# Kernel optimization log

Measured on AMD Instinct MI355X. Metric: run time of the kernel, lower is better.

## Reference

```python
"""Hybrid YOCO-style decoder trunk: mLSTM self-decoder layer(s) followed by
differential-attention cross-decoder layer(s) that all read ONE shared K/V.

Each layer (sandwich RMSNorm around every sub-layer):
  x += 0.5 * post(SwiGLU_1(pre(x)))          macaron half-step FFN
  x +=       post(Mixer(pre(x)))             mLSTM (A layers) / diff-attn (B layers)
  x += 0.5 * post(SwiGLU_2(pre(x)))          macaron half-step FFN
  x +=       post((p[i] W_ple) * sigmoid(pre(x) W_gate))   per-layer input embedding
After the last A layer: shared K/V = RMSNorm(x) W_kv, used by every B layer.

Inputs:  x (BATCH, SEQ, D_MODEL) f32, p (DEPTH, BATCH, SEQ, 256) f32, weights.
Output:  (BATCH, SEQ, D_MODEL).
"""
import math
import jax
import jax.numpy as jnp
from jax import lax

D_MODEL = 1024
BATCH = 4
SEQ = 8192
DEPTH = 2

N_A_LAYERS = DEPTH // 2
N_B_LAYERS = DEPTH - N_A_LAYERS
PLE_DIM = 256
D_FF = 2816
EPS = 1e-6
N_SUBNORMS = 8

MLSTM_HEADS = 4
MLSTM_DV = D_MODEL // MLSTM_HEADS
MLSTM_DK = MLSTM_DV // 2
MLSTM_CHUNK = 128
MLSTM_QK_W = MLSTM_HEADS * MLSTM_DK
MLSTM_IN = 2 * MLSTM_QK_W + 2 * D_MODEL + 2 * MLSTM_HEADS

DIFF_HEAD_DIM = 64
DIFF_HEADS = D_MODEL // (2 * DIFF_HEAD_DIM)
Q_BLOCK = 128


def rms_norm(x, g):
    xf = x.astype(jnp.float32)
    y = xf * lax.rsqrt(jnp.mean(xf * xf, axis=-1, keepdims=True) + EPS)
    return (y * g.astype(jnp.float32)).astype(x.dtype)


def swiglu(x, w_in, w_out):
    gate, up = jnp.split(x @ w_in, 2, axis=-1)
    return (jax.nn.silu(gate) * up) @ w_out


def mlstm_chunkwise(q, k, v, log_i, log_f):
    """Stabilised chunkwise-parallel mLSTM.
    q,k: (B,H,S,DK); v: (B,H,S,DV); log_i, log_f: (B,H,S). Returns (B,H,S,DV) f32."""
    B, H, S, DK = q.shape
    DV = v.shape[-1]
    L = MLSTM_CHUNK
    NC = S // L
    q, k, v = (t.astype(jnp.float32) for t in (q, k, v))

    def chunks(t):
        return jnp.moveaxis(t.reshape(B, H, NC, L, *t.shape[3:]), 2, 0)

    xs = tuple(chunks(t) for t in (q, k, v, log_i, log_f))
    causal = jnp.tril(jnp.ones((L, L), dtype=bool))

    def step(carry, inp):
        C, n, m = carry
        qj, kj, vj, li, lf = inp
        b = jnp.cumsum(lf, axis=-1)
        d = b[..., :, None] - b[..., None, :] + li[..., None, :]
        d = jnp.where(causal, d, -jnp.inf)
        inter = b + m[..., None]
        m_t = jnp.maximum(inter, jnp.max(d, axis=-1))
        w = jnp.exp(d - m_t[..., None])
        s_inter = jnp.exp(inter - m_t)
        qk = jnp.einsum('bhtd,bhsd->bhts', qj, kj) * w
        num = (jnp.einsum('bhts,bhsv->bhtv', qk, vj)
               + s_inter[..., None] * jnp.einsum('bhtd,bhdv->bhtv', qj, C))
        den = jnp.sum(qk, axis=-1) + s_inter * jnp.einsum('bhtd,bhd->bht', qj, n)
        h = num / jnp.maximum(jnp.abs(den), jnp.exp(-m_t))[..., None]
        bL = b[..., -1]
        g = bL[..., None] - b + li
        m_new = jnp.maximum(bL + m, jnp.max(g, axis=-1))
        sc = jnp.exp(g - m_new[..., None])
        decay = jnp.exp(bL + m - m_new)
        C_new = decay[..., None, None] * C + jnp.einsum('bhs,bhsd,bhsv->bhdv', sc, kj, vj)
        n_new = decay[..., None] * n + jnp.einsum('bhs,bhsd->bhd', sc, kj)
        return (C_new, n_new, m_new), h

    init = (jnp.zeros((B, H, DK, DV), jnp.float32),
            jnp.zeros((B, H, DK), jnp.float32),
            jnp.full((B, H), -jnp.inf, jnp.float32))
    _, hs = lax.scan(step, init, xs)
    return jnp.moveaxis(hs, 0, 2).reshape(B, H, S, DV)


def mlstm_mixer(x, w_in, b_gates, head_norm, w_out):
    B, S, _ = x.shape
    proj = x @ w_in
    q, k, v, o, gates = jnp.split(
        proj, [MLSTM_QK_W, 2 * MLSTM_QK_W, 2 * MLSTM_QK_W + D_MODEL,
               2 * MLSTM_QK_W + 2 * D_MODEL], axis=-1)

    def heads(t, d):
        return t.reshape(B, S, MLSTM_HEADS, d).transpose(0, 2, 1, 3)

    q = heads(q, MLSTM_DK)
    k = heads(k, MLSTM_DK) * (MLSTM_DK ** -0.5)
    v = heads(v, MLSTM_DV)
    gates = gates.astype(jnp.float32) + b_gates.astype(jnp.float32)
    log_i = gates[..., :MLSTM_HEADS].transpose(0, 2, 1)
    log_f = jax.nn.log_sigmoid(gates[..., MLSTM_HEADS:]).transpose(0, 2, 1)
    h = mlstm_chunkwise(q, k, v, log_i, log_f)
    h = rms_norm(h, head_norm[:, None, :])
    h = h.transpose(0, 2, 1, 3).reshape(B, S, D_MODEL).astype(x.dtype)
    return (jax.nn.sigmoid(o) * h) @ w_out


def shared_kv(x, kv_norm, w_kv):
    """K: (B, 2*DIFF_HEADS, S, DH); V: (B, DIFF_HEADS, S, 2*DH)."""
    B, S, _ = x.shape
    kv = rms_norm(x, kv_norm) @ w_kv
    k, v = jnp.split(kv, 2, axis=-1)
    k = k.reshape(B, S, 2 * DIFF_HEADS, DIFF_HEAD_DIM).transpose(0, 2, 1, 3)
    v = v.reshape(B, S, DIFF_HEADS, 2 * DIFF_HEAD_DIM).transpose(0, 2, 1, 3)
    return k, v


def diff_attention(x, k_sh, v_sh, w_q, lam_vecs, subln, w_out, lam_init):
    B, S, _ = x.shape
    H, DH = DIFF_HEADS, DIFF_HEAD_DIM
    q = (x @ w_q).reshape(B, S, 2 * H, DH).transpose(0, 2, 1, 3) * (DH ** -0.5)
    lv = lam_vecs.astype(jnp.float32)
    lam = jnp.exp(jnp.sum(lv[0] * lv[1])) - jnp.exp(jnp.sum(lv[2] * lv[3])) + lam_init
    nb = S // Q_BLOCK
    qb = jnp.moveaxis(q.reshape(B, 2 * H, nb, Q_BLOCK, DH), 2, 0)
    key_pos = jnp.arange(S)

    def block(args):
        qi, start = args
        s = jnp.einsum('bhqd,bhkd->bhqk', qi, k_sh).astype(jnp.float32)
        qpos = start + jnp.arange(Q_BLOCK)
        s = jnp.where(key_pos[None, :] <= qpos[:, None], s, -jnp.inf)
        a = jax.nn.softmax(s, axis=-1).reshape(B, H, 2, Q_BLOCK, S)
        diff = a[:, :, 0] - lam * a[:, :, 1]
        return jnp.einsum('bhqk,bhkv->bhqv', diff.astype(v_sh.dtype), v_sh)

    o = lax.map(block, (qb, jnp.arange(nb) * Q_BLOCK))
    o = o.transpose(1, 2, 0, 3, 4).reshape(B, H, S, 2 * DH)
    o = rms_norm(o, subln) * (1.0 - lam_init)
    o = o.transpose(0, 2, 1, 3).reshape(B, S, D_MODEL).astype(x.dtype)
    return o @ w_out


def setup_inputs(seed: int = 0) -> dict:
    key = jax.random.key(seed)
    ks = jax.random.split(key, 20)
    f32 = jnp.float32

    def nrm(k, shape, fan_in):
        return jax.random.normal(k, shape, f32) * (fan_in ** -0.5)

    def gain(k, shape):
        return 1.0 + 0.05 * jax.random.normal(k, shape, f32)

    f_bias = jnp.linspace(3.0, 6.0, MLSTM_HEADS, dtype=f32)
    b_gates = jnp.concatenate(
        [0.1 * jax.random.normal(ks[8], (N_A_LAYERS, MLSTM_HEADS), f32),
         f_bias[None, :] + 0.1 * jax.random.normal(ks[9], (N_A_LAYERS, MLSTM_HEADS), f32)], axis=-1)
    return {
        "x": jax.random.normal(ks[0], (BATCH, SEQ, D_MODEL), f32),
        "p": jax.random.normal(ks[1], (DEPTH, BATCH, SEQ, PLE_DIM), f32),
        "norm_g": gain(ks[2], (DEPTH, N_SUBNORMS, D_MODEL)),
        "w_ffn_in": nrm(ks[3], (DEPTH, 2, D_MODEL, 2 * D_FF), D_MODEL),
        "w_ffn_out": nrm(ks[4], (DEPTH, 2, D_FF, D_MODEL), D_FF),
        "w_ple_proj": nrm(ks[5], (DEPTH, PLE_DIM, D_MODEL), PLE_DIM),
        "w_ple_gate": nrm(ks[6], (DEPTH, D_MODEL, D_MODEL), D_MODEL),
        "mlstm_w_in": nrm(ks[7], (N_A_LAYERS, D_MODEL, MLSTM_IN), D_MODEL),
        "mlstm_b_gates": b_gates,
        "mlstm_head_norm": gain(ks[10], (N_A_LAYERS, MLSTM_HEADS, MLSTM_DV)),
        "mlstm_w_out": nrm(ks[11], (N_A_LAYERS, D_MODEL, D_MODEL), D_MODEL),
        "kv_norm": gain(ks[12], (D_MODEL,)),
        "w_kv": nrm(ks[13], (D_MODEL, 2 * D_MODEL), D_MODEL),
        "diff_w_q": nrm(ks[14], (N_B_LAYERS, D_MODEL, D_MODEL), D_MODEL),
        "diff_lambda": 0.1 * jax.random.normal(ks[15], (N_B_LAYERS, 4, DIFF_HEAD_DIM), f32),
        "diff_subln": gain(ks[16], (N_B_LAYERS, 2 * DIFF_HEAD_DIM)),
        "diff_w_out": nrm(ks[17], (N_B_LAYERS, D_MODEL, D_MODEL), D_MODEL),
    }


def reference(x, p, norm_g, w_ffn_in, w_ffn_out, w_ple_proj, w_ple_gate,
              mlstm_w_in, mlstm_b_gates, mlstm_head_norm, mlstm_w_out,
              kv_norm, w_kv, diff_w_q, diff_lambda, diff_subln, diff_w_out):
    k_sh = None
    v_sh = None
    for layer in range(DEPTH):
        g = norm_g[layer]
        h = swiglu(rms_norm(x, g[0]), w_ffn_in[layer, 0], w_ffn_out[layer, 0])
        x = x + 0.5 * rms_norm(h, g[1])
        h = rms_norm(x, g[2])
        if layer < N_A_LAYERS:
            h = mlstm_mixer(h, mlstm_w_in[layer], mlstm_b_gates[layer],
                            mlstm_head_norm[layer], mlstm_w_out[layer])
        else:
            j = layer - N_A_LAYERS
            lam_init = 0.8 - 0.6 * math.exp(-0.3 * layer)
            h = diff_attention(h, k_sh, v_sh, diff_w_q[j], diff_lambda[j],
                               diff_subln[j], diff_w_out[j], lam_init)
        x = x + rms_norm(h, g[3])
        h = swiglu(rms_norm(x, g[4]), w_ffn_in[layer, 1], w_ffn_out[layer, 1])
        x = x + 0.5 * rms_norm(h, g[5])
        gate = jax.nn.sigmoid(rms_norm(x, g[6]) @ w_ple_gate[layer])
        e = p[layer].astype(x.dtype) @ w_ple_proj[layer]
        x = x + rms_norm(e * gate, g[7])
        if layer == N_A_LAYERS - 1:
            k_sh, v_sh = shared_kv(x, kv_norm, w_kv)
    return x
```

## Files before the change

### kernel.hip

```cpp
#include <hip/hip_runtime.h>
#include <cstdio>
#include <cstdint>
namespace pg8 {
#define PG8_LAS __attribute__((address_space(3)))
typedef unsigned short bf16_t;
typedef short bf16x8 __attribute__((ext_vector_type(8)));
typedef float f32x4 __attribute__((ext_vector_type(4)));
typedef unsigned u32x4 __attribute__((ext_vector_type(4)));
constexpr int BM = 256, BK = 64, HALF = 128, HTB = HALF * BK * 2  , STAGE_BYTES = 8 * HTB, NXCD = 8, WGM = 8;

__host__ __device__ __forceinline__ int lds_byte(int r, int c) { const int st = (r >> 4) * 2 + (c >> 5), rr = r & 15, cc = c & 31, ob = rr * 64 + cc * 2; return st * 1024 + (ob ^ (((ob >> 9) & 1) << 5)); }
__host__ __device__ __forceinline__ void stage_rc(int b, int& R, int& C) { const int st = b / 1024, sb = b % 1024, swz = sb ^ (((sb >> 9) & 1) << 5); R = (st >> 1) * 16 + swz / 64; C = (st & 1) * 32 + (swz % 64) / 2; }
__host__ __device__ __forceinline__ int perm32(int rho) { const int n = rho >> 4, i = rho & 15; return 8 * (i >> 2) + 4 * n + (i & 3); }

struct Unit { int pm, pn; };
struct Gemm { const bf16_t* A; const bf16_t* Bt; int M, N, K; };

struct StaticOrder {
    int nM, nN, nwg, G, c;
    __host__ __device__ void init(int M, int N, int G_, int c_) { nM = M / BM; nN = N / BM; nwg = nM * nN; G = G_; c = c_; }
    __host__ __device__ bool next(int i, Unit& u) const {
        const long L = (long)i * G + c; if (L >= nwg) return false;
        int wgid = (int)L; { const int q = nwg / NXCD, r = nwg % NXCD, xcd = wgid % NXCD, off = wgid / NXCD; wgid = (xcd < r ? xcd * (q + 1) : r * (q + 1) + (xcd - r) * q) + off; }
        const int nig = WGM * nN, gid = wgid / nig, fm = gid * WGM, gsz = (nM - fm) < WGM ? (nM - fm) : WGM;
// ... 246 lines not shown
      asm volatile("ds_read_b64_tr_b16 %0,%1 offset:%c2":"=&v"(hi[ks]):"v"(vb),"i"(d0*4096+ks*1024+512):"memory");}
    asm volatile("s_waitcnt lgkmcnt(0)":::"memory");SBAR();
    #define PK(k) (bf16x8){lo[k][0],lo[k][1],lo[k][2],lo[k][3],hi[k][0],hi[k][1],hi[k][2],hi[k][3]}
    o[d0]=__builtin_amdgcn_mfma_f32_32x32x16_bf16(pa0,PK(0),o[d0],0,0,0);
    o[d0]=__builtin_amdgcn_mfma_f32_32x32x16_bf16(pa1,PK(1),o[d0],0,0,0);
    o[d0]=__builtin_amdgcn_mfma_f32_32x32x16_bf16(pa2,PK(2),o[d0],0,0,0);
    o[d0]=__builtin_amdgcn_mfma_f32_32x32x16_bf16(pa3,PK(3),o[d0],0,0,0);
    #undef PK
  }
}

#ifndef ATTN_STORE16
#define ATTN_STORE16(p,v) (*(u32x4*)(p)=(v))
#endif
template<int THRL> __device__ __forceinline__ void attn_unit(int b,int h,int vcol,int ocol,int qb,const bf16*Q,const bf16*__restrict__ K,const bf16*__restrict__ V,bf16*O,char*shm){
  int tid_=threadIdx.x; asm volatile("":"+v"(tid_)); const int tid=tid_,lane=tid&63,r32=lane&31,hi=lane>>5; const int wid=__builtin_amdgcn_readfirstlane(tid>>6);
  const long rowbase=(long)b*SEQ; const int q0=qb*QB;
  const bf16*Qw=Q+(rowbase+q0+wid*QBLK)*DM+h*D;
  const bf16*Kh=K+rowbase*DM+h*D,*Vh=V+rowbase*DM+vcol;
  const unsigned lds0=(unsigned)(uintptr_t)shm;
  float*wsf=(float*)(shm+LDS_WS)+wid*64;
  const bf16*ksrc=Kh+wid*8; const unsigned koff=(unsigned)(lane*DM)*2u;
  const bf16*vsrc=Vh+(long)(16*(wid&3))*DM+(wid>>2)*32; const unsigned voff=(unsigned)((lane>>2)*DM+(lane&3)*8)*2u;
  const unsigned kdst=lds0+LDS_K+wid*1024, vdst=lds0+LDS_V+wid*1024, vdst2=lds0+LDS_V2+wid*1024;
  #define DMA_K(t,slot) glds16s(ksrc+(long)(t)*KVBLK*DM,koff,(unsigned)__builtin_amdgcn_readfirstlane(kdst+(slot)))
  #define DMA_V(t,slot) do{ glds16s(vsrc+(long)(t)*KVBLK*DM,voff,(unsigned)__builtin_amdgcn_readfirstlane(vdst+(slot))); glds16s(vsrc+64+(long)(t)*KVBLK*DM,voff,(unsigned)__builtin_amdgcn_readfirstlane(vdst2+(slot))); }while(0)
  const int vb0=(int)(lds0+LDS_V)+((lane>>4)&1)*32+(lane&3)*8+(4*hi+((lane&15)>>2))*64;
  const char*Kbase=shm+LDS_K; bf16x8 kf[8];
  const lds_cptr shm3=(lds_cptr)shm; const lds_cptr kp0=shm3+LDS_K+hi*1024+r32*16; const lds_cptr vp0=shm3+LDS_V+((lane>>4)&1)*32+(lane&3)*8+(4*hi+((lane&15)>>2))*64;
  const int NT=(q0+QB)/KVBLK;
  DMA_K(0,0);DMA_V(0,0);DMA_K(1,SLOTB);
  bf16x8 qr[4];
  #pragma unroll
  for(int d0=0;d0<4;++d0)qr[d0]=*reinterpret_cast<const bf16x8*>(&Qw[(long)r32*DM+d0*16+hi*8]);
  float mhat=0.f,l_reg=0.f;f32x16 o[4];o[0]=f32x16{};o[1]=f32x16{};o[2]=f32x16{};o[3]=f32x16{};const f32x16 zero16=f32x16{};
  const int qrel=wid*QBLK+r32;
  #define CMASK(P0,P1,t) do{int jb_=(t)-(NT-4); if(jb_>=0)cmask(P0,P1,jb_,qrel,hi);}while(0)
  bool resc=false;
  #define START(P0,P1) do{ const float rm=rowmax(P0,P1); resc=false; \
    { const float dl=rm; mhat=fadd_s(mhat,dl); \
      _Pragma("unroll") for(int r=0;r<16;++r){P0[r]=fsub_s(P0[r],dl);P1[r]=fsub_s(P1[r],dl);} \
      } \
    _Pragma("unroll") for(int r=0;r<16;++r)P0[r]=__builtin_amdgcn_exp2f(P0[r]); }while(0)
  #define RESC() do{ if(resc){ asm volatile("s_waitcnt lgkmcnt(0)":::"memory"); \
      _Pragma("unroll") for(int d_=0;d_<4;++d_) _Pragma("unroll") for(int r=0;r<16;++r)o[d_][r]*=wsf[crow(r,hi)]; } }while(0)
  f32x16 pA0,pA1,pB0,pB1;
  int sl_prev=0,sl_cur=0,sl_next=SLOTB;
  #define ROT() do{sl_prev=sl_cur;sl_cur=sl_next;sl_next=(sl_next==(NSLOT-1)*SLOTB)?0:sl_next+SLOTB;}while(0)
  DMA_K(2,2*SLOTB);
  WAIT_BAR(3);
  qkt(pA0,pA1,Kbase,qr,zero16,r32,hi);asm volatile("s_nop 15\n\ts_nop 7":"+v"(pA0),"+v"(pA1));CMASK(pA0,pA1,0);
  START(pA0,pA1);
  _Pragma("unroll") for(int r=0;r<16;++r)pA1[r]=__builtin_amdgcn_exp2f(pA1[r]);
  WAIT_BAR(0);
  DMA_K(3,0);DMA_V(1,SLOTB);
  ROT();
  kload8(kf,kp0+sl_cur);
  WAIT_BAR(3);
  s16x4 vlo[8],vhi[8]; u32x4 pw0,pw1,pw2,pw3;
  #define PKW(P,B) cvtpk_s(P[B],P[B+1])
  #define PAF(k) __builtin_bit_cast(bf16x8,pw##k)
  #define VFR(i) (bf16x8){vlo[i][0],vlo[i][1],vlo[i][2],vlo[i][3],vhi[i][0],vhi[i][1],vhi[i][2],vhi[i][3]}
  #define PIN(x) asm volatile("":"+v"(x))
  #define MX3(a,b,c) __builtin_fmaxf(__builtin_fmaxf((a),(b)),(c))
  #define GAPA(MF,A0,A1,A2,A3,W0,W1,PW) do{ MF; sacc+=A0; sacc+=A1; sacc+=A2; sacc+=A3; PIN(sacc); W0; W1; PIN(PW); SBAR(); }while(0)
  #define EX(v) __builtin_amdgcn_exp2f(v)
  #define GAPB(MF,X,B) do{ MF; X[B]=EX(X[B]); X[B+1]=EX(X[B+1]); PIN(X); SBAR(); }while(0)
  #define VRD(i) do{ vlo[i]=vtr(vp_+(((i)>>2)*4096+((i)&3)*1024)); vhi[i]=vtr(vp_+(((i)>>2)*4096+((i)&3)*1024+512)); }while(0)
  #define VRD2(i) do{ vlo[i]=vtr(vp_+((LDS_V2-LDS_V)+((i)>>2)*4096+((i)&3)*1024)); vhi[i]=vtr(vp_+((LDS_V2-LDS_V)+((i)>>2)*4096+((i)&3)*1024+512)); SBAR(); }while(0)
  #define VFR2(i) VFR(i)
  #define KRD(G,j) do{ if(G){ kload2(kf,kp0+sl_next,j); SBAR(); } }while(0)
  #define STEP(C0,C1,P0,P1,t,GK,GV,GL) do{ SBAR(); \
    const lds_cptr vp_=vp0+sl_prev; \
    VRD(0); SBAR(); float sacc=(P0[0]+P0[1]); \
    GAPA(C0=__builtin_amdgcn_mfma_f32_32x32x16_bf16(kf[0],qr[0],zero16,0,0,0), P0[2],P0[3],P0[4],P0[5],     pw0[0]=PKW(P0,0), pw0[1]=PKW(P0,2), pw0); \
    VRD(4); SBAR(); GAPA(C1=__builtin_amdgcn_mfma_f32_32x32x16_bf16(kf[1],qr[0],zero16,0,0,0), P0[6],P0[7],P0[8],P0[9],     pw0[2]=PKW(P0,4), pw0[3]=PKW(P0,6), pw0); \
    VRD(1); SBAR(); GAPA(C0=__builtin_amdgcn_mfma_f32_32x32x16_bf16(kf[2],qr[1],C0,0,0,0),   P0[10],P0[11],P0[12],P0[13], pw1[0]=PKW(P0,8), pw1[1]=PKW(P0,10), pw1); \
    VRD(5); SBAR(); GAPA(C1=__builtin_amdgcn_mfma_f32_32x32x16_bf16(kf[3],qr[1],C1,0,0,0),   P0[14],P0[15],P1[0],P1[1],   pw1[2]=PKW(P0,12),pw1[3]=PKW(P0,14), pw1); \
    VRD(2); SBAR(); GAPA(C0=__builtin_amdgcn_mfma_f32_32x32x16_bf16(kf[4],qr[2],C0,0,0,0),   P1[2],P1[3],P1[4],P1[5],     pw2[0]=PKW(P1,0), pw2[1]=PKW(P1,2), pw2); \
    VRD(6); SBAR(); GAPA(C1=__builtin_amdgcn_mfma_f32_32x32x16_bf16(kf[5],qr[2],C1,0,0,0),   P1[6],P1[7],P1[8],P1[9],     pw2[2]=PKW(P1,4), pw2[3]=PKW(P1,6), pw2); \
    VRD(3); SBAR(); GAPA(C0=__builtin_amdgcn_mfma_f32_32x32x16_bf16(kf[6],qr[3],C0,0,0,0),   P1[10],P1[11],P1[12],P1[13], pw3[0]=PKW(P1,8), pw3[1]=PKW(P1,10), pw3); \
    VRD(7); SBAR(); GAPA(C1=__builtin_amdgcn_mfma_f32_32x32x16_bf16(kf[7],qr[3],C1,0,0,0),   P1[14],P1[15],0.f,0.f,       pw3[2]=PKW(P1,12),pw3[3]=PKW(P1,14), pw3); \
    l_reg+=sacc; \
    if(GK){DMA_K((t)+3,sl_cur);} if(GV){DMA_V((t)+1,sl_next);} \
    CMASK(C0,C1,t); \
    _Pragma("unroll") for(int r=0;r<16;++r){C0[r]-=mhat;C1[r]-=mhat;} \
    { float a=MX3(C0[0],C0[1],C1[0]),b=MX3(C0[2],C0[3],C1[1]); a=MX3(a,C1[2],C1[3]); \
      _Pragma("unroll") for(int r=4;r<16;r+=4){a=MX3(a,C0[r],C0[r+1]);b=MX3(b,C0[r+2],C0[r+3]);a=MX3(a,C1[r],C1[r+1]);b=MX3(b,C1[r+2],C1[r+3]);} \
      float rm=__builtin_fmaxf(a,b); { auto rr=__builtin_amdgcn_permlane32_swap(__float_as_uint(rm),__float_as_uint(rm),false,false); rm=__builtin_fmaxf(__uint_as_float(rr[0]),__uint_as_float(rr[1])); } \
      resc=false; \
      if(__builtin_expect(__any(rm>(float)THRL),0)){ const float dl=__builtin_fmaxf(rm,0.f); mhat+=dl; \
        _Pragma("unroll") for(int r=0;r<16;++r){C0[r]-=dl;C1[r]-=dl;} \
        const float f=__builtin_amdgcn_exp2f(-dl); l_reg*=f; if(hi==0)wsf[r32]=f; resc=true; } } \
    SBAR(); \
    GAPB(o[0]=__builtin_amdgcn_mfma_f32_32x32x16_bf16(PAF(0),VFR(0),o[0],0,0,0), C0,0); VRD2(0); \
    GAPB(o[1]=__builtin_amdgcn_mfma_f32_32x32x16_bf16(PAF(0),VFR(4),o[1],0,0,0), C0,2); VRD2(4); \
    KRD(GL,0); GAPB(o[0]=__builtin_amdgcn_mfma_f32_32x32x16_bf16(PAF(1),VFR(1),o[0],0,0,0), C0,4); VRD2(1); \
    KRD(GL,1); GAPB(o[1]=__builtin_amdgcn_mfma_f32_32x32x16_bf16(PAF(1),VFR(5),o[1],0,0,0), C0,6); VRD2(5); \
    KRD(GL,2); GAPB(o[0]=__builtin_amdgcn_mfma_f32_32x32x16_bf16(PAF(2),VFR(2),o[0],0,0,0), C0,8); VRD2(2); \
    KRD(GL,3); GAPB(o[1]=__builtin_amdgcn_mfma_f32_32x32x16_bf16(PAF(2),VFR(6),o[1],0,0,0), C0,10); VRD2(6); \
    GAPB(o[0]=__builtin_amdgcn_mfma_f32_32x32x16_bf16(PAF(3),VFR(3),o[0],0,0,0), C0,12); VRD2(3); \
    GAPB(o[1]=__builtin_amdgcn_mfma_f32_32x32x16_bf16(PAF(3),VFR(7),o[1],0,0,0), C0,14); VRD2(7); \
    GAPB(o[2]=__builtin_amdgcn_mfma_f32_32x32x16_bf16(PAF(0),VFR2(0),o[2],0,0,0), C1,0); \
    GAPB(o[3]=__builtin_amdgcn_mfma_f32_32x32x16_bf16(PAF(0),VFR2(4),o[3],0,0,0), C1,2); \
    GAPB(o[2]=__builtin_amdgcn_mfma_f32_32x32x16_bf16(PAF(1),VFR2(1),o[2],0,0,0), C1,4); \
    GAPB(o[3]=__builtin_amdgcn_mfma_f32_32x32x16_bf16(PAF(1),VFR2(5),o[3],0,0,0), C1,6); \
    GAPB(o[2]=__builtin_amdgcn_mfma_f32_32x32x16_bf16(PAF(2),VFR2(2),o[2],0,0,0), C1,8); \
    GAPB(o[3]=__builtin_amdgcn_mfma_f32_32x32x16_bf16(PAF(2),VFR2(6),o[3],0,0,0), C1,10); \
    GAPB(o[2]=__builtin_amdgcn_mfma_f32_32x32x16_bf16(PAF(3),VFR2(3),o[2],0,0,0), C1,12); \
    GAPB(o[3]=__builtin_amdgcn_mfma_f32_32x32x16_bf16(PAF(3),VFR2(7),o[3],0,0,0), C1,14); \
    }while(0)
  int t=1;
  #undef CMASK
  #define CMASK(P0,P1,t) do{}while(0)
  for(;t+5<NT;t+=2){
    STEP(pB0,pB1,pA0,pA1,t,true,true,true);     WAIT_BAR(3); RESC(); ROT();
    STEP(pA0,pA1,pB0,pB1,t+1,true,true,true);   WAIT_BAR(3); RESC(); ROT();
  }
  #undef CMASK
  #define CMASK(P0,P1,t) do{int jb_=(t)-(NT-4); if(jb_>=0)cmask(P0,P1,jb_,qrel,hi);}while(0)
  #define ENDW(tt) do{ if((tt)+3<NT){WAIT_BAR(3);} else if((tt)+2<NT){WAIT_BAR(2);} else {WAIT_BAR(0);} }while(0)
  for(;t+1<NT;t+=2){
    STEP(pB0,pB1,pA0,pA1,t,(t+3<NT),(t+1<NT),(t+1<NT));       ENDW(t);   RESC(); ROT();
    STEP(pA0,pA1,pB0,pB1,t+1,(t+4<NT),(t+2<NT),(t+2<NT));     ENDW(t+1); RESC(); ROT();
  }
  STEP(pB0,pB1,pA0,pA1,NT-1,false,false,false); RESC();
  { float sacc=pB0[0]+pB0[1]; _Pragma("unroll") for(int r=2;r<16;++r)sacc+=pB0[r]; _Pragma("unroll") for(int r=0;r<16;++r)sacc+=pB1[r]; l_reg+=sacc;
    pw0=(u32x4){PKW(pB0,0),PKW(pB0,2),PKW(pB0,4),PKW(pB0,6)};pw1=(u32x4){PKW(pB0,8),PKW(pB0,10),PKW(pB0,12),PKW(pB0,14)};pw2=(u32x4){PKW(pB1,0),PKW(pB1,2),PKW(pB1,4),PKW(pB1,6)};pw3=(u32x4){PKW(pB1,8),PKW(pB1,10),PKW(pB1,12),PKW(pB1,14)};
    SBAR(); pv(o,vb0+sl_cur,PAF(0),PAF(1),PAF(2),PAF(3)); pv(o+2,vb0+(LDS_V2-LDS_V)+sl_cur,PAF(0),PAF(1),PAF(2),PAF(3)); }
  #undef PKW
  #undef PAF
  #undef VFR
  #undef PIN
  #undef MX3
  #undef GAPA
  #undef GAPB
  #undef EX
  #undef VRD
  #undef VRD2
  #undef VFR2
  #undef KRD
  #undef STEP
  #undef ENDW
  {auto rr=__builtin_amdgcn_permlane32_swap(__float_as_uint(l_reg),__float_as_uint(l_reg),false,false);l_reg=__uint_as_float(rr[0])+__uint_as_float(rr[1]);}
  if(hi==0)wsf[32+r32]=l_reg;asm volatile("s_waitcnt lgkmcnt(0)":::"memory");
  float rli[16];
  #pragma unroll
  for(int r=0;r<16;++r)rli[r]=__builtin_amdgcn_rcpf(wsf[32+crow(r,hi)]);
  bf16*Ow=O+(rowbase+q0+wid*QBLK)*OPITCH+ocol;
  #pragma unroll
  for(int hh=0;hh<2;++hh){ bf16*stg=(bf16*)(shm+LDS_OST)+wid*2048;
    #pragma unroll
    for(int r=0;r<16;++r){const int orow=crow(r,hi);
      #pragma unroll
      for(int d0=0;d0<2;++d0)stg[orow*64+d0*32+r32]=__float2bfloat16(o[2*hh+d0][r]*rli[r]);}
    asm volatile("s_waitcnt lgkmcnt(0)":::"memory");
    #pragma unroll
    for(int i=0;i<4;++i){const int row=i*8+(lane>>3),ch=lane&7; const u32x4 v=*(const u32x4*)(stg+row*64+ch*8); ATTN_STORE16(Ow+hh*64+(long)row*OPITCH+ch*8,v);}
    asm volatile("s_waitcnt lgkmcnt(0)":::"memory"); }
  asm volatile("s_waitcnt lgkmcnt(0)\n\ts_barrier":::"memory");
  #undef DMA_K
  #undef DMA_V
  #undef CMASK
  #undef START
  #undef RESC
  #undef ROT
}
constexpr int ATTN_LDS_BYTES=LDS_BYTES;
template<int THRL> __device__ __forceinline__ void diffattn_phase(char*lds,const bf16*Q,const bf16*K,const bf16*V,bf16*O,int vcu,int G){
  for(int cmb=vcu;cmb<512;cmb+=G){
    const int bh=cmb>>3,s=cmb&7,b=bh>>4,map=bh&15;
    #pragma unroll 1
    for(int i=0;i<4;++i){ const int qb=(i==0)?s:(i==1)?15-s:(i==2)?16+s:31-s;
      attn_unit<THRL>(b,map,(map>>1)*128,map*128,qb,Q,K,V,O,lds); }
  }
}
#undef SBAR
#undef WAIT_BAR
}

// ... 397 lines not shown
    __syncthreads();
    if (threadIdx.x == 0) {
        unsigned* bar = b.bar;
        __builtin_amdgcn_s_waitcnt(0);
        unsigned nloc = b.st[0], nx = b.st[1];
        if (nloc == 0u) { xcd_barrier_complete(bar, b.x, nloc, nx); b.st[0] = nloc; b.st[1] = nx; }
        const unsigned old = xb_add(&bar[XB_XSUB(b.x)], 1u);
        const unsigned gen = old / nloc;
        if (old + 1u == (gen + 1u) * nloc) {
            __builtin_amdgcn_fence(__ATOMIC_RELEASE, "agent");
            asm volatile("s_waitcnt vmcnt(0)" ::: "memory");
            const unsigned og = xb_add(&bar[XB_TOP], 1u);
            const unsigned tg = og / nx;
            if (og + 1u == (tg + 1u) * nx) xb_add(&bar[XB_TOPGEN], 1u);
            else XB_SPIN(xb_ld(&bar[XB_TOPGEN]) == tg, bar);
            __builtin_amdgcn_fence(__ATOMIC_ACQUIRE, "agent");
            xb_add(&bar[XB_XGEN(b.x)], 1u);
            asm volatile("s_waitcnt vmcnt(0)" ::: "memory");
        } else {
            XB_SPIN(xb_ld(&bar[XB_XGEN(b.x)]) == gen, bar);
            __builtin_amdgcn_fence(__ATOMIC_ACQUIRE, "agent");
            asm volatile("s_waitcnt vmcnt(0)" ::: "memory");
        }
    }
    __syncthreads();
}

struct Args { const float* in[17]; float* out; unsigned char* ws; };
#define GAS __attribute__((address_space(1)))
struct ArgsG { const GAS float* in[17]; GAS float* out; GAS unsigned char* ws; };
typedef const __attribute__((address_space(4))) ArgsG* KArgs;
#define PHASE_BEGIN() \
    KArgs kp = (KArgs)__builtin_amdgcn_kernarg_segment_ptr(); asm volatile("" : "+s"(kp)); \
    int tid = threadIdx.x; asm volatile("" : "+v"(tid)); int bx = blockIdx.x; asm volatile("" : "+s"(bx)); \
    const int lane = tid & 63, wave = __builtin_amdgcn_readfirstlane(tid >> 6); const int G = gridDim.x; \
    const int vcu = (G % 8 == 0) ? (bx % 8) * (G / 8) + bx / 8 : bx; const int gw = vcu * NWAVES + wave, NGW = G * NWAVES; \
    unsigned char* ws = (unsigned char*)kp->ws; (void)lane; (void)gw; (void)NGW; (void)vcu; (void)ws;
#define GSYNC_CG() do { __builtin_amdgcn_fence(__ATOMIC_RELEASE, "agent"); cg::this_grid().sync(); __builtin_amdgcn_fence(__ATOMIC_ACQUIRE, "agent"); } while (0)
#define GSYNC() do { KArgs kq_ = (KArgs)__builtin_amdgcn_kernarg_segment_ptr(); asm volatile("" : "+s"(kq_)); \
    XcdBarrier b_; b_.bar = (unsigned*)((unsigned char*)kq_->ws + WS_BAR); b_.x = xb_xcc_id(); b_.st = (volatile LAS unsigned*)(lds + LDS_MISC); xcd_barrier(b_); } while (0)

template <int MODE, bool RS> __device__ __forceinline__ void run_gemm(LAS unsigned char* lds, const bf16* A, const bf16* B, int N, int K, bf16* O, int ldc, int split_cols, size_t split_stride, int sc_lo, int sc_hi, float scale, const float* rs) {
    pg8::Gemm g{A, B, TOK, N, K}; pg8::StaticOrder S; S.init(TOK, N, (int)gridDim.x, (int)blockIdx.x);
    pg8::EpiX<MODE, RS> E{O, ldc, split_cols, split_stride, sc_lo, sc_hi, scale, rs};
    pg8::gemm_phase<pg8::EpiX<MODE, RS>, pg8::StaticOrder, true, true>(lds, g, S, E);
}

constexpr int I_FI = (D / 64) * (2 * FF / 32), I_FO = (FF / 64) * (D / 32), I_PP = (PLE / 64) * (D / 32), I_DD = (D / 64) * (D / 32), I_MI = (D / 64) * (3072 / 32), I_KV = (D / 64) * (2048 / 32);
#define XP1(cnt, src, K_, LDW_, N_, dstoff, MODE_, G_) if (r < (cnt)) { xpose_item((src), (K_), (LDW_), (N_), (bf16*)(ws + (dstoff)), (MODE_), scr, r, lane, (G_)); continue; } r -= (cnt);
#define XPOSE_LOOP(TOTAL, ...) do { extern __shared__ __attribute__((aligned(16))) unsigned char lds_x_[]; LAS float* scr = (LAS float*)((LAS unsigned char*)lds_x_ + wave * 16384); \
    const float* ngp = ((const float*)kp->in[2]); (void)ngp; \
    for (int it = gw; it < (TOTAL); it += NGW) { int r = it; __VA_ARGS__ } } while (0)
#define XP_FFN(L, I) \
    XP1(I_FI, ((const float*)kp->in[3]) + (size_t)((L) * 2 + (I)) * D * 2 * FF, D, 2 * FF, 2 * FF, W_FFN_IN + (size_t)((L) * 2 + (I)) * 11 * MiB, 1, ngp + (size_t)((L) * 8 + (I) * 4) * D)
#define XP_FFO(L, I) \
    XP1(I_FO, ((const float*)kp->in[4]) + (size_t)((L) * 2 + (I)) * FF * D, FF, D, D, W_FFN_OUT + (size_t)((L) * 2 + (I)) * 11 * MiB / 2, 0, (const float*)nullptr)
#define XP_PLE(L) \
    XP1(I_DD, ((const float*)kp->in[6]) + (size_t)(L) * D * D, D, D, D, W_PLE_GATE + (size_t)(L) * 2 * MiB, 0, ngp + (size_t)((L) * 8 + 6) * D) \
    XP1(I_PP, ((const float*)kp->in[5]) + (size_t)(L) * PLE * D, PLE, D, D, W_PLE_PROJ + (size_t)(L) * MiB / 2, 0, (const float*)nullptr)

__device__ __forceinline__ void ph_prologue(LAS unsigned char* lds) {
    PHASE_BEGIN();
#ifndef NO_XP
    XPOSE_LOOP(I_FI, XP_FFN(0, 0));
#endif
    { float* WG8 = (float*)(ws + R_WG8); const float* wi = ((const float*)kp->in[7]);
      for (int i = gw * 64 + lane; i < D * 8; i += NGW * 64) WG8[i] = wi[(size_t)(i >> 3) * MINW + 3072 + (i & 7)]; }
    RowP a{}; a.xin_f = ((const float*)kp->in[0]); a.xout_b = (bf16*)(ws + WS_XN); a.rms = (float*)(ws + WS_RSTD);
    row_phase(a, gw, NGW, lane);
}
template <int LAYER, int HALF> __device__ __forceinline__ void ph_ffn_in(LAS unsigned char* lds) {
    PHASE_BEGIN();
#ifndef NO_G1
    run_gemm<1, false>(lds, (const bf16*)(ws + WS_XN), (const bf16*)(ws + W_FFN_IN + (size_t)(LAYER * 2 + HALF) * 11 * MiB), 2 * FF, D, (bf16*)(ws + WS_R), FF, 0, 0, 0, 0, 1.f, (const float*)(ws + WS_RSTD));
#endif
    XPOSE_LOOP(I_FO, XP_FFO(LAYER, HALF));
}
template <int LAYER, int HALF> __device__ __forceinline__ void ph_ffn_out(LAS unsigned char* lds) {
    PHASE_BEGIN();
#ifndef NO_G0A
    run_gemm<0, false>(lds, (const bf16*)(ws + WS_R), (const bf16*)(ws + W_FFN_OUT + (size_t)(LAYER * 2 + HALF) * 11 * MiB / 2), D, FF, (bf16*)(ws + WS_H), D, 0, 0, 0, 0, 1.f, nullptr);
#endif
}
template <int LAYER, int HALF> __device__ __forceinline__ void ph_row_ffn() {
    PHASE_BEGIN();
    const float* ng = ((const float*)kp->in[2]) + (size_t)LAYER * 8 * D;
    RowP a{}; if (LAYER == 0 && HALF == 0) a.xin_f = ((const float*)kp->in[0]); else a.xin_b = (const bf16*)(ws + WS_XN);
    a.xout_b = (bf16*)(ws + WS_XN); a.rms = (float*)(ws + WS_RSTD); a.h = (const bf16*)(ws + WS_H); a.gpost = ng + (HALF ? 5 : 1) * D; a.hscale = 0.5f;
    if (LAYER == 0 && HALF == 0) { a.g1 = ng + 2 * D; a.wg = (const float*)(ws + R_WG8); a.bg = ((const float*)kp->in[8]); a.gates = (float*)(ws + R_GATES); }
    if (HALF == 1) { a.psrc = ((const float*)kp->in[1]) + (size_t)LAYER * TOK * PLE; a.pdst = (bf16*)(ws + WS_R); }
    row_phase(a, gw, NGW, lane);
    if (LAYER == 0 && HALF == 0) XPOSE_LOOP(I_MI, XP1(I_MI, ((const float*)kp->in[7]), D, MINW, 3072, W_MIN, 0, ngp + (size_t)2 * D));
    if (HALF == 1) XPOSE_LOOP(I_DD + I_PP, XP_PLE(LAYER));
    if (LAYER == 1 && HALF == 0) XPOSE_LOOP(I_DD + I_KV, XP1(I_DD, ((const float*)kp->in[13]), D, D, D, W_Q, 0, ngp + (size_t)10 * D) XP1(I_KV, ((const float*)kp->in[12]), D, 2048, 2048, W_KV, 0, ((const float*)kp->in[11])));
}
template <int LAYER> __device__ __forceinline__ void ph_mix_in(LAS unsigned char* lds) {
    PHASE_BEGIN();
#ifndef NO_G0M
    if (LAYER == 0) run_gemm<0, false>(lds, (const bf16*)(ws + WS_XN), (const bf16*)(ws + W_MIN), 3072, D, (bf16*)(ws + WS_R), 3072, 0, 0, 512, 1024, KSCALE, (const float*)(ws + WS_RSTD));
    else {
        run_gemm<0, false>(lds, (const bf16*)(ws + WS_XN), (const bf16*)(ws + W_Q), 1024, D, (bf16*)(ws + WS_H), 1024, 0, 0, 0, 1024, attn_body::C2, (const float*)(ws + WS_RSTD));
        run_gemm<0, false>(lds, (const bf16*)(ws + WS_XKV), (const bf16*)(ws + W_KV), 2048, D, (bf16*)(ws + WS_R), 1024, 1024, (size_t)TOK * 1024, 0, 0, 1.f, (const float*)(ws + WS_RSTD_KV));
    }
#endif
}
__device__ __forceinline__ void ph_m1(LAS unsigned char* lds) { PHASE_BEGIN();
#ifndef NO_M1
    m1_phase(lds, (const bf16*)(ws + WS_R), (const float*)(ws + R_GATES), (bf16*)(ws + WS_H), (float*)(ws + R_NB), (float*)(ws + R_STATS), vcu, G, tid);
#endif
}
__device__ __forceinline__ void ph_m2() { PHASE_BEGIN();
#ifndef NO_M2
    m2_phase((const bf16*)(ws + WS_H), (bf16*)(ws + WS_XKV), (const float*)(ws + R_NB), (float*)(ws + R_NS), (const float*)(ws + R_STATS), (float*)(ws + R_MS), vcu, G, tid);
#endif
    XPOSE_LOOP(I_DD, XP1(I_DD, ((const float*)kp->in[10]), D, D, D, W_MOUT, 0, (const float*)nullptr));
}
__device__ __forceinline__ void ph_m3(LAS unsigned char* lds) { PHASE_BEGIN();
#ifndef NO_M3
    m3_phase(lds, (const bf16*)(ws + WS_R), (const float*)(ws + R_GATES), (const bf16*)(ws + WS_XKV), (const float*)(ws + R_NS), (const float*)(ws + R_MS), ((const float*)kp->in[9]), (bf16*)(unsigned char*)kp->out, vcu, G, tid);
#endif
}
__device__ __forceinline__ void ph_att(unsigned char* lds_generic) { PHASE_BEGIN();
#ifndef NO_ATT
    attn_body::diffattn_phase<8>((char*)lds_generic, (const attn_body::bf16*)(ws + WS_H), (const attn_body::bf16*)(ws + WS_R), (const attn_body::bf16*)(ws + WS_R + 64 * MiB), (attn_body::bf16*)(unsigned char*)kp->out, vcu, G);
#endif
}
__device__ __forceinline__ void ph_cmb() { PHASE_BEGIN();
    cmb_phase((const bf16*)(unsigned char*)kp->out, ((const float*)kp->in[14]), ((const float*)kp->in[15]), (bf16*)(ws + WS_R + 128 * MiB), gw, NGW, lane);
    XPOSE_LOOP(I_DD, XP1(I_DD, ((const float*)kp->in[16]), D, D, D, W_O, 0, (const float*)nullptr));
}
template <int LAYER> __device__ __forceinline__ void ph_mix_out(LAS unsigned char* lds) {
    PHASE_BEGIN();
#ifndef NO_G0B
    run_gemm<0, false>(lds, (LAYER == 0) ? (const bf16*)(unsigned char*)kp->out : (const bf16*)(ws + WS_R + 128 * MiB), (const bf16*)(ws + ((LAYER == 0) ? W_MOUT : W_O)), D, D, (bf16*)(ws + WS_H), D, 0, 0, 0, 0, 1.f, nullptr);
#endif
}
template <int LAYER> __device__ __forceinline__ void ph_row_mix() {
    PHASE_BEGIN();
    const float* ng = ((const float*)kp->in[2]) + (size_t)LAYER * 8 * D;
    RowP a{}; a.xin_b = (const bf16*)(ws + WS_XN); a.xout_b = (bf16*)(ws + WS_XN); a.rms = (float*)(ws + WS_RSTD); a.h = (const bf16*)(ws + WS_H); a.gpost = ng + 3 * D; a.hscale = 1.f;
    row_phase(a, gw, NGW, lane);
    XPOSE_LOOP(I_FI, XP_FFN(LAYER, 1));
}
template <int LAYER> __device__ __forceinline__ void ph_ple(LAS unsigned char* lds) {
    PHASE_BEGIN();
#ifndef NO_G2
    run_gemm<2, false>(lds, (const bf16*)(ws + WS_XN), (const bf16*)(ws + W_PLE_GATE + (size_t)LAYER * 2 * MiB), D, D, (bf16*)(ws + WS_H), D, 0, 0, 0, 0, 1.f, (const float*)(ws + WS_RSTD));
#endif
#ifndef NO_G3
    run_gemm<3, false>(lds, (const bf16*)(ws + WS_R), (const bf16*)(ws + W_PLE_PROJ + (size_t)LAYER * MiB / 2), D, PLE, (bf16*)(ws + WS_H), D, 0, 0, 0, 0, 1.f, nullptr);
#endif
}
template <int LAYER> __device__ __forceinline__ void ph_row_ple() {
    PHASE_BEGIN();
    const float* ng = ((const float*)kp->in[2]) + (size_t)LAYER * 8 * D;
    RowP a{}; a.xin_b = (const bf16*)(ws + WS_XN); a.h = (const bf16*)(ws + WS_H); a.gpost = ng + 7 * D; a.hscale = 1.f;
    if (LAYER == 0) { a.xout_b = (bf16*)(ws + WS_XN); a.rms = (float*)(ws + WS_RSTD); a.xkv = (bf16*)(ws + WS_XKV); }
    else { a.xout_f = (float*)kp->out; a.rms = (float*)(ws + WS_RSTD); }
    row_phase(a, gw, NGW, lane);
    if (LAYER == 0) XPOSE_LOOP(I_FI, XP_FFN(1, 0));
}

#ifndef REP_M
#define REP_M 1
#endif
#ifndef REP_ATT
#define REP_ATT 1
#endif
#ifndef REP_FFN
#define REP_FFN 1
#endif
#define FFN(L, H) for (int r_ = 0; r_ < REP_FFN; ++r_) { ph_ffn_in<L, H>(lds); GSYNC(); ph_ffn_out<L, H>(lds); GSYNC(); }
__global__ void __launch_bounds__(NWAVES * 64, 2) yoco_fwd(Args args) {
    extern __shared__ __attribute__((aligned(16))) unsigned char lds_[];
    LAS unsigned char* lds = (LAS unsigned char*)lds_;
    { PHASE_BEGIN(); if (tid == 0) { volatile LAS unsigned* st = (volatile LAS unsigned*)(lds + LDS_MISC); st[0] = 0u; st[1] = 0u; }
      (void)xcd_barrier_post((unsigned*)(ws + WS_BAR), (volatile LAS unsigned*)(lds + LDS_MISC)); }
    ph_prologue(lds);
    { KArgs kz_ = (KArgs)__builtin_amdgcn_kernarg_segment_ptr(); asm volatile("" : "+s"(kz_)); if (__builtin_expect(kz_->ws == nullptr, 0)) GSYNC_CG(); }
    GSYNC();
    FFN(0, 0) ph_row_ffn<0, 0>(); GSYNC();
    ph_mix_in<0>(lds); GSYNC(); for (int r_ = 0; r_ < REP_M; ++r_) { ph_m1(lds); GSYNC(); ph_m2(); GSYNC(); ph_m3(lds); GSYNC(); } ph_mix_out<0>(lds); GSYNC(); ph_row_mix<0>(); GSYNC();
    FFN(0, 1) ph_row_ffn<0, 1>(); GSYNC();
    ph_ple<0>(lds); GSYNC(); ph_row_ple<0>(); GSYNC();
    FFN(1, 0) ph_row_ffn<1, 0>(); GSYNC();
    ph_mix_in<1>(lds); GSYNC(); for (int r_ = 0; r_ < REP_ATT; ++r_) { ph_att(lds_); GSYNC(); } ph_cmb(); GSYNC(); ph_mix_out<1>(lds); GSYNC(); ph_row_mix<1>(); GSYNC();
    FFN(1, 1) ph_row_ffn<1, 1>(); GSYNC();
    ph_ple<1>(lds); GSYNC(); ph_row_ple<1>();
}

extern "C" void kernel_launch(void* const* d_in, const int* in_sizes, int n_in, void* d_out, int out_size, void* d_ws, size_t ws_size, hipStream_t stream) {
    static int grid = 0;
    if (grid == 0) {
        if (n_in != 17 || out_size != TOK * D || ws_size < WS_END) { fprintf(stderr, "kernel_launch: unexpected shapes (n_in %d, out %d, ws %zu)\n", n_in, out_size, ws_size); grid = -1; return; }
        int dev = 0, cus = 0, per_cu = 0;
        hipGetDevice(&dev); hipDeviceGetAttribute(&cus, hipDeviceAttributeMultiprocessorCount, dev);
        if (hipFuncSetAttribute((const void*)yoco_fwd, hipFuncAttributeMaxDynamicSharedMemorySize, LDS_BYTES) != hipSuccess) { fprintf(stderr, "kernel_launch: hipFuncSetAttribute failed\n"); grid = -1; return; }
        if (hipOccupancyMaxActiveBlocksPerMultiprocessor(&per_cu, (const void*)yoco_fwd, NWAVES * 64, LDS_BYTES) != hipSuccess || per_cu < 1) { fprintf(stderr, "kernel_launch: occupancy query says %d\n", per_cu); per_cu = 1; }
        (void)hipGetLastError();
        grid = cus;
    }
    if (grid < 0) return;
    if (hipMemsetAsync((char*)d_ws + WS_BAR, 0, 16384, stream) != hipSuccess) { fprintf(stderr, "kernel_launch: memset failed\n"); return; }
    Args a{};
    for (int i = 0; i < 17; ++i) a.in[i] = (const float*)d_in[i];
    a.out = (float*)d_out; a.ws = (unsigned char*)d_ws;
    void* kargs[] = {&a};
    hipError_t e = hipLaunchCooperativeKernel((const void*)yoco_fwd, dim3(grid), dim3(NWAVES * 64), kargs, LDS_BYTES, stream);
    if (e != hipSuccess) fprintf(stderr, "kernel_launch: cooperative launch failed: %s (grid %d)\n", hipGetErrorString(e), grid);
}
```

Measured before the change: 4.444 ms.

## Move softmax row-sum into PV gaps and hoist FFN-out weight transposes earlier

The attention step no longer accumulates the probability row-sum during the QK^T MFMA gaps. It accumulates the current tile's exponentiated values in the PV MFMA gaps instead, and the first tile's sum is added right after its exp. This moves VALU work to slots next to the exps and drops the separate tail sum. Separately, the FFN-out weight transpose/convert moves out of the FFN-in GEMM phase into the earlier row phases, where it is merged with the FFN-in transpose. This shifts conversion work off the GEMM critical phase but lengthens the row phases.

```diff
diff --git a/kernel.hip b/kernel.hip
--- a/kernel.hip
+++ b/kernel.hip
@@ -322,6 +322,7 @@
   qkt(pA0,pA1,Kbase,qr,zero16,r32,hi);asm volatile("s_nop 15\n\ts_nop 7":"+v"(pA0),"+v"(pA1));CMASK(pA0,pA1,0);
   START(pA0,pA1);
   _Pragma("unroll") for(int r=0;r<16;++r)pA1[r]=__builtin_amdgcn_exp2f(pA1[r]);
+  { float s0_=0.f; _Pragma("unroll") for(int r=0;r<16;++r){s0_+=pA0[r];s0_+=pA1[r];} l_reg+=s0_; }
   WAIT_BAR(0);
   DMA_K(3,0);DMA_V(1,SLOTB);
   ROT();
@@ -333,16 +334,16 @@
   #define VFR(i) (bf16x8){vlo[i][0],vlo[i][1],vlo[i][2],vlo[i][3],vhi[i][0],vhi[i][1],vhi[i][2],vhi[i][3]}
   #define PIN(x) asm volatile("":"+v"(x))
   #define MX3(a,b,c) __builtin_fmaxf(__builtin_fmaxf((a),(b)),(c))
-  #define GAPA(MF,A0,A1,A2,A3,W0,W1,PW) do{ MF; sacc+=A0; sacc+=A1; sacc+=A2; sacc+=A3; PIN(sacc); W0; W1; PIN(PW); SBAR(); }while(0)
+  #define GAPA(MF,A0,A1,A2,A3,W0,W1,PW) do{ MF; W0; W1; PIN(PW); SBAR(); }while(0)
   #define EX(v) __builtin_amdgcn_exp2f(v)
-  #define GAPB(MF,X,B) do{ MF; X[B]=EX(X[B]); X[B+1]=EX(X[B+1]); PIN(X); SBAR(); }while(0)
+  #define GAPB(MF,X,B,S0,S1) do{ MF; X[B]=EX(X[B]); X[B+1]=EX(X[B+1]); sacc+=S0; sacc+=S1; PIN(sacc); PIN(X); SBAR(); }while(0)
   #define VRD(i) do{ vlo[i]=vtr(vp_+(((i)>>2)*4096+((i)&3)*1024)); vhi[i]=vtr(vp_+(((i)>>2)*4096+((i)&3)*1024+512)); }while(0)
   #define VRD2(i) do{ vlo[i]=vtr(vp_+((LDS_V2-LDS_V)+((i)>>2)*4096+((i)&3)*1024)); vhi[i]=vtr(vp_+((LDS_V2-LDS_V)+((i)>>2)*4096+((i)&3)*1024+512)); SBAR(); }while(0)
   #define VFR2(i) VFR(i)
   #define KRD(G,j) do{ if(G){ kload2(kf,kp0+sl_next,j); SBAR(); } }while(0)
   #define STEP(C0,C1,P0,P1,t,GK,GV,GL) do{ SBAR(); \
     const lds_cptr vp_=vp0+sl_prev; \
-    VRD(0); SBAR(); float sacc=(P0[0]+P0[1]); \
+    VRD(0); SBAR(); \
     GAPA(C0=__builtin_amdgcn_mfma_f32_32x32x16_bf16(kf[0],qr[0],zero16,0,0,0), P0[2],P0[3],P0[4],P0[5],     pw0[0]=PKW(P0,0), pw0[1]=PKW(P0,2), pw0); \
     VRD(4); SBAR(); GAPA(C1=__builtin_amdgcn_mfma_f32_32x32x16_bf16(kf[1],qr[0],zero16,0,0,0), P0[6],P0[7],P0[8],P0[9],     pw0[2]=PKW(P0,4), pw0[3]=PKW(P0,6), pw0); \
     VRD(1); SBAR(); GAPA(C0=__builtin_amdgcn_mfma_f32_32x32x16_bf16(kf[2],qr[1],C0,0,0,0),   P0[10],P0[11],P0[12],P0[13], pw1[0]=PKW(P0,8), pw1[1]=PKW(P0,10), pw1); \
@@ -351,7 +352,6 @@
     VRD(6); SBAR(); GAPA(C1=__builtin_amdgcn_mfma_f32_32x32x16_bf16(kf[5],qr[2],C1,0,0,0),   P1[6],P1[7],P1[8],P1[9],     pw2[2]=PKW(P1,4), pw2[3]=PKW(P1,6), pw2); \
     VRD(3); SBAR(); GAPA(C0=__builtin_amdgcn_mfma_f32_32x32x16_bf16(kf[6],qr[3],C0,0,0,0),   P1[10],P1[11],P1[12],P1[13], pw3[0]=PKW(P1,8), pw3[1]=PKW(P1,10), pw3); \
     VRD(7); SBAR(); GAPA(C1=__builtin_amdgcn_mfma_f32_32x32x16_bf16(kf[7],qr[3],C1,0,0,0),   P1[14],P1[15],0.f,0.f,       pw3[2]=PKW(P1,12),pw3[3]=PKW(P1,14), pw3); \
-    l_reg+=sacc; \
     if(GK){DMA_K((t)+3,sl_cur);} if(GV){DMA_V((t)+1,sl_next);} \
     CMASK(C0,C1,t); \
     _Pragma("unroll") for(int r=0;r<16;++r){C0[r]-=mhat;C1[r]-=mhat;} \
@@ -363,22 +363,23 @@
         _Pragma("unroll") for(int r=0;r<16;++r){C0[r]-=dl;C1[r]-=dl;} \
         const float f=__builtin_amdgcn_exp2f(-dl); l_reg*=f; if(hi==0)wsf[r32]=f; resc=true; } } \
     SBAR(); \
-    GAPB(o[0]=__builtin_amdgcn_mfma_f32_32x32x16_bf16(PAF(0),VFR(0),o[0],0,0,0), C0,0); VRD2(0); \
-    GAPB(o[1]=__builtin_amdgcn_mfma_f32_32x32x16_bf16(PAF(0),VFR(4),o[1],0,0,0), C0,2); VRD2(4); \
-    KRD(GL,0); GAPB(o[0]=__builtin_amdgcn_mfma_f32_32x32x16_bf16(PAF(1),VFR(1),o[0],0,0,0), C0,4); VRD2(1); \
-    KRD(GL,1); GAPB(o[1]=__builtin_amdgcn_mfma_f32_32x32x16_bf16(PAF(1),VFR(5),o[1],0,0,0), C0,6); VRD2(5); \
-    KRD(GL,2); GAPB(o[0]=__builtin_amdgcn_mfma_f32_32x32x16_bf16(PAF(2),VFR(2),o[0],0,0,0), C0,8); VRD2(2); \
-    KRD(GL,3); GAPB(o[1]=__builtin_amdgcn_mfma_f32_32x32x16_bf16(PAF(2),VFR(6),o[1],0,0,0), C0,10); VRD2(6); \
-    GAPB(o[0]=__builtin_amdgcn_mfma_f32_32x32x16_bf16(PAF(3),VFR(3),o[0],0,0,0), C0,12); VRD2(3); \
-    GAPB(o[1]=__builtin_amdgcn_mfma_f32_32x32x16_bf16(PAF(3),VFR(7),o[1],0,0,0), C0,14); VRD2(7); \
-    GAPB(o[2]=__builtin_amdgcn_mfma_f32_32x32x16_bf16(PAF(0),VFR2(0),o[2],0,0,0), C1,0); \
-    GAPB(o[3]=__builtin_amdgcn_mfma_f32_32x32x16_bf16(PAF(0),VFR2(4),o[3],0,0,0), C1,2); \
-    GAPB(o[2]=__builtin_amdgcn_mfma_f32_32x32x16_bf16(PAF(1),VFR2(1),o[2],0,0,0), C1,4); \
-    GAPB(o[3]=__builtin_amdgcn_mfma_f32_32x32x16_bf16(PAF(1),VFR2(5),o[3],0,0,0), C1,6); \
-    GAPB(o[2]=__builtin_amdgcn_mfma_f32_32x32x16_bf16(PAF(2),VFR2(2),o[2],0,0,0), C1,8); \
-    GAPB(o[3]=__builtin_amdgcn_mfma_f32_32x32x16_bf16(PAF(2),VFR2(6),o[3],0,0,0), C1,10); \
-    GAPB(o[2]=__builtin_amdgcn_mfma_f32_32x32x16_bf16(PAF(3),VFR2(3),o[2],0,0,0), C1,12); \
-    GAPB(o[3]=__builtin_amdgcn_mfma_f32_32x32x16_bf16(PAF(3),VFR2(7),o[3],0,0,0), C1,14); \
+    float sacc=0.f; \
+    GAPB(o[0]=__builtin_amdgcn_mfma_f32_32x32x16_bf16(PAF(0),VFR(0),o[0],0,0,0), C0,0,0.f,0.f); VRD2(0); \
+    GAPB(o[1]=__builtin_amdgcn_mfma_f32_32x32x16_bf16(PAF(0),VFR(4),o[1],0,0,0), C0,2,C0[0],C0[1]); VRD2(4); \
+    KRD(GL,0); GAPB(o[0]=__builtin_amdgcn_mfma_f32_32x32x16_bf16(PAF(1),VFR(1),o[0],0,0,0), C0,4,C0[2],C0[3]); VRD2(1); \
+    KRD(GL,1); GAPB(o[1]=__builtin_amdgcn_mfma_f32_32x32x16_bf16(PAF(1),VFR(5),o[1],0,0,0), C0,6,C0[4],C0[5]); VRD2(5); \
+    KRD(GL,2); GAPB(o[0]=__builtin_amdgcn_mfma_f32_32x32x16_bf16(PAF(2),VFR(2),o[0],0,0,0), C0,8,C0[6],C0[7]); VRD2(2); \
+    KRD(GL,3); GAPB(o[1]=__builtin_amdgcn_mfma_f32_32x32x16_bf16(PAF(2),VFR(6),o[1],0,0,0), C0,10,C0[8],C0[9]); VRD2(6); \
+    GAPB(o[0]=__builtin_amdgcn_mfma_f32_32x32x16_bf16(PAF(3),VFR(3),o[0],0,0,0), C0,12,C0[10],C0[11]); VRD2(3); \
+    GAPB(o[1]=__builtin_amdgcn_mfma_f32_32x32x16_bf16(PAF(3),VFR(7),o[1],0,0,0), C0,14,C0[12],C0[13]); VRD2(7); \
+    GAPB(o[2]=__builtin_amdgcn_mfma_f32_32x32x16_bf16(PAF(0),VFR2(0),o[2],0,0,0), C1,0,C0[14],C0[15]); \
+    GAPB(o[3]=__builtin_amdgcn_mfma_f32_32x32x16_bf16(PAF(0),VFR2(4),o[3],0,0,0), C1,2,C1[0],C1[1]); \
+    GAPB(o[2]=__builtin_amdgcn_mfma_f32_32x32x16_bf16(PAF(1),VFR2(1),o[2],0,0,0), C1,4,C1[2],C1[3]); \
+    GAPB(o[3]=__builtin_amdgcn_mfma_f32_32x32x16_bf16(PAF(1),VFR2(5),o[3],0,0,0), C1,6,C1[4],C1[5]); \
+    GAPB(o[2]=__builtin_amdgcn_mfma_f32_32x32x16_bf16(PAF(2),VFR2(2),o[2],0,0,0), C1,8,C1[6],C1[7]); \
+    GAPB(o[3]=__builtin_amdgcn_mfma_f32_32x32x16_bf16(PAF(2),VFR2(6),o[3],0,0,0), C1,10,C1[8],C1[9]); \
+    GAPB(o[2]=__builtin_amdgcn_mfma_f32_32x32x16_bf16(PAF(3),VFR2(3),o[2],0,0,0), C1,12,C1[10],C1[11]); \
+    GAPB(o[3]=__builtin_amdgcn_mfma_f32_32x32x16_bf16(PAF(3),VFR2(7),o[3],0,0,0), C1,14,C1[12],C1[13]); sacc+=C1[14]; sacc+=C1[15]; l_reg+=sacc; \
     }while(0)
   int t=1;
   #undef CMASK
@@ -395,7 +396,7 @@
     STEP(pA0,pA1,pB0,pB1,t+1,(t+4<NT),(t+2<NT),(t+2<NT));     ENDW(t+1); RESC(); ROT();
   }
   STEP(pB0,pB1,pA0,pA1,NT-1,false,false,false); RESC();
-  { float sacc=pB0[0]+pB0[1]; _Pragma("unroll") for(int r=2;r<16;++r)sacc+=pB0[r]; _Pragma("unroll") for(int r=0;r<16;++r)sacc+=pB1[r]; l_reg+=sacc;
+  {
     pw0=(u32x4){PKW(pB0,0),PKW(pB0,2),PKW(pB0,4),PKW(pB0,6)};pw1=(u32x4){PKW(pB0,8),PKW(pB0,10),PKW(pB0,12),PKW(pB0,14)};pw2=(u32x4){PKW(pB1,0),PKW(pB1,2),PKW(pB1,4),PKW(pB1,6)};pw3=(u32x4){PKW(pB1,8),PKW(pB1,10),PKW(pB1,12),PKW(pB1,14)};
     SBAR(); pv(o,vb0+sl_cur,PAF(0),PAF(1),PAF(2),PAF(3)); pv(o+2,vb0+(LDS_V2-LDS_V)+sl_cur,PAF(0),PAF(1),PAF(2),PAF(3)); }
   #undef PKW
@@ -899,8 +900,7 @@
     const float* ngp = ((const float*)kp->in[2]); (void)ngp; \
     for (int it = gw; it < (TOTAL); it += NGW) { int r = it; __VA_ARGS__ } } while (0)
 #define XP_FFN(L, I) \
-    XP1(I_FI, ((const float*)kp->in[3]) + (size_t)((L) * 2 + (I)) * D * 2 * FF, D, 2 * FF, 2 * FF, W_FFN_IN + (size_t)((L) * 2 + (I)) * 11 * MiB, 1, ngp + (size_t)((L) * 8 + (I) * 4) * D)
-#define XP_FFO(L, I) \
+    XP1(I_FI, ((const float*)kp->in[3]) + (size_t)((L) * 2 + (I)) * D * 2 * FF, D, 2 * FF, 2 * FF, W_FFN_IN + (size_t)((L) * 2 + (I)) * 11 * MiB, 1, ngp + (size_t)((L) * 8 + (I) * 4) * D) \
     XP1(I_FO, ((const float*)kp->in[4]) + (size_t)((L) * 2 + (I)) * FF * D, FF, D, D, W_FFN_OUT + (size_t)((L) * 2 + (I)) * 11 * MiB / 2, 0, (const float*)nullptr)
 #define XP_PLE(L) \
     XP1(I_DD, ((const float*)kp->in[6]) + (size_t)(L) * D * D, D, D, D, W_PLE_GATE + (size_t)(L) * 2 * MiB, 0, ngp + (size_t)((L) * 8 + 6) * D) \
@@ -909,7 +909,7 @@
 __device__ __forceinline__ void ph_prologue(LAS unsigned char* lds) {
     PHASE_BEGIN();
 #ifndef NO_XP
-    XPOSE_LOOP(I_FI, XP_FFN(0, 0));
+    XPOSE_LOOP(I_FI + I_FO, XP_FFN(0, 0));
 #endif
     { float* WG8 = (float*)(ws + R_WG8); const float* wi = ((const float*)kp->in[7]);
       for (int i = gw * 64 + lane; i < D * 8; i += NGW * 64) WG8[i] = wi[(size_t)(i >> 3) * MINW + 3072 + (i & 7)]; }
@@ -921,7 +921,6 @@
 #ifndef NO_G1
     run_gemm<1, false>(lds, (const bf16*)(ws + WS_XN), (const bf16*)(ws + W_FFN_IN + (size_t)(LAYER * 2 + HALF) * 11 * MiB), 2 * FF, D, (bf16*)(ws + WS_R), FF, 0, 0, 0, 0, 1.f, (const float*)(ws + WS_RSTD));
 #endif
-    XPOSE_LOOP(I_FO, XP_FFO(LAYER, HALF));
 }
 template <int LAYER, int HALF> __device__ __forceinline__ void ph_ffn_out(LAS unsigned char* lds) {
     PHASE_BEGIN();
@@ -987,7 +986,7 @@
     const float* ng = ((const float*)kp->in[2]) + (size_t)LAYER * 8 * D;
     RowP a{}; a.xin_b = (const bf16*)(ws + WS_XN); a.xout_b = (bf16*)(ws + WS_XN); a.rms = (float*)(ws + WS_RSTD); a.h = (const bf16*)(ws + WS_H); a.gpost = ng + 3 * D; a.hscale = 1.f;
     row_phase(a, gw, NGW, lane);
-    XPOSE_LOOP(I_FI, XP_FFN(LAYER, 1));
+    XPOSE_LOOP(I_FI + I_FO, XP_FFN(LAYER, 1));
 }
 template <int LAYER> __device__ __forceinline__ void ph_ple(LAS unsigned char* lds) {
     PHASE_BEGIN();
@@ -1005,7 +1004,7 @@
     if (LAYER == 0) { a.xout_b = (bf16*)(ws + WS_XN); a.rms = (float*)(ws + WS_RSTD); a.xkv = (bf16*)(ws + WS_XKV); }
     else { a.xout_f = (float*)kp->out; a.rms = (float*)(ws + WS_RSTD); }
     row_phase(a, gw, NGW, lane);
-    if (LAYER == 0) XPOSE_LOOP(I_FI, XP_FFN(1, 0));
+    if (LAYER == 0) XPOSE_LOOP(I_FI + I_FO, XP_FFN(1, 0));
 }
 
 #ifndef REP_M
```

After: 4.408 ms (median of 2 runs). About the same (-0.8%).
